# Performance work log

Measured on AMD Instinct MI355X. Metric: run time of the kernel, lower is better.

The kernel has to match this reference:

```python
import jax, jax.numpy as jnp
from jax import lax

D_MODEL = 2048
BATCH = 16
SEQ = 256
DEPTH = 2
DEC_BATCH = 2
DEC_SEQ = 1024
PAST_LEN = 256

GRID_W = 64
HEAD_DIM = 128
N_Q_HEADS = 8
N_KV_HEADS = 2
Q_PER_KV = N_Q_HEADS // N_KV_HEADS
ATT_WIDTH = N_Q_HEADS * HEAD_DIM
KV_WIDTH = N_KV_HEADS * HEAD_DIM
HG_HEADS = 8
HG_DK = 128
HG_DV = 128
HG_KW = HG_HEADS * HG_DK
HG_VW = HG_HEADS * HG_DV
IN_AB = ATT_WIDTH + 2 * KV_WIDTH + 3 * HG_KW + 2 * HG_VW
MIX_WIDTH = ATT_WIDTH + HG_VW
N_AB_LAYERS = (DEPTH + 1) // 2
N_C_LAYERS = DEPTH // 2
POOL_WINDOWS = (2, 4, 8, 16)
POOL_GROUP = D_MODEL // len(POOL_WINDOWS)
D_FF = 4 * D_MODEL
Q_BLOCK = 128
HG_CHUNK = 16
ROPE_THETA = 10000.0
ROPE_HALF = HEAD_DIM // 2
EPS = 1e-6
N_MOD = 6


def rmsnorm(x, gain):
    xf = x.astype(jnp.float32)
    y = xf * lax.rsqrt(jnp.mean(xf * xf, axis=-1, keepdims=True) + EPS)
    return (y * gain.astype(jnp.float32)).astype(x.dtype)


def adaln_params(cvec, w_ada_l, b_ada_l):
    m = jax.nn.silu(cvec) @ w_ada_l + b_ada_l
    return jnp.split(m[:, None, :], N_MOD, axis=-1)


def modulate(x, gain, shift, scale):
    return rmsnorm(x, gain) * (1 + scale) + shift


def axial_rope(x):
    T = x.shape[1]
    rows = T // GRID_W
    row = jnp.repeat(jnp.arange(rows), GRID_W).astype(jnp.float32)
    col = jnp.tile(jnp.arange(GRID_W), rows).astype(jnp.float32)
    inv = ROPE_THETA ** (-jnp.arange(0, ROPE_HALF, 2, dtype=jnp.float32) / ROPE_HALF)
    ar = row[:, None] * inv
    ac = col[:, None] * inv
    ang = jnp.concatenate([ar, ar, ac, ac], axis=-1)
    bshape = (1, T) + (1,) * (x.ndim - 3) + (HEAD_DIM,)
    cos = jnp.cos(ang).reshape(bshape)
    sin = jnp.sin(ang).reshape(bshape)
    xf = x.astype(jnp.float32)
    a, b, c, d = jnp.split(xf, 4, axis=-1)
    rot = jnp.concatenate([-b, a, -d, c], axis=-1)
    return (xf * cos + rot * sin).astype(x.dtype)


def attend(q, k, v):
    B, Tq = q.shape[0], q.shape[1]
    nb = Tq // Q_BLOCK
    qb = jnp.moveaxis(q.reshape(B, nb, Q_BLOCK, N_KV_HEADS, Q_PER_KV, HEAD_DIM), 1, 0)
    scale = HEAD_DIM ** -0.5

    def one_block(qblk):
        s = jnp.einsum('bqhgd,bkhd->bhgqk', qblk, k).astype(jnp.float32) * scale
        p = jax.nn.softmax(s, axis=-1)
        return jnp.einsum('bhgqk,bkhd->bqhgd', p.astype(v.dtype), v)

    out = lax.map(one_block, qb)
    return jnp.moveaxis(out, 0, 1).reshape(B, Tq, ATT_WIDTH)


def hgrn_scan(q, logf, k, i, s0):
    B, T, H, _ = q.shape
    N = T // HG_CHUNK
    r = lambda a: a.reshape(B, N, HG_CHUNK, H, a.shape[-1])
    q, logf, k, i = r(q), r(logf), r(k), r(i)
    b = jnp.cumsum(logf, axis=2)
    mask = jnp.tril(jnp.ones((HG_CHUNK, HG_CHUNK), dtype=bool))
    diff = b[:, :, :, None] - b[:, :, None]
    decay = jnp.exp(jnp.where(mask[None, None, :, :, None, None], diff, -jnp.inf))
    att = jnp.einsum('bnthd,bnshd,bntshd->bnhts', q, k, decay)
    o = jnp.einsum('bnhts,bnshe->bnthe', att, i)
    b_last = b[:, :, -1]
    dS = jnp.einsum('bnshd,bnshe->bnhde', k * jnp.exp(b_last[:, :, None] - b), i)
    a = jnp.exp(b_last)

    def step(S, xs):
        a_n, dS_n = xs
        return a_n[..., None] * S + dS_n, S

    s_fin, s_starts = lax.scan(step, s0, (jnp.swapaxes(a, 0, 1), jnp.swapaxes(dS, 0, 1)))
    s_starts = jnp.swapaxes(s_starts, 0, 1)
    o = o + jnp.einsum('bnthd,bnhde->bnthe', q * jnp.exp(b), s_starts)
    return o.reshape(B, T, H, i.shape[-1]), s_fin


def mixer_ab(h, w_in, w_out, q_gain, k_gain, o_gain, lb, ctx_k=None, ctx_v=None, s0_f=None, s0_b=None):
    B, T, _ = h.shape
    latent = ctx_k is not None
    sizes = [ATT_WIDTH, KV_WIDTH, KV_WIDTH, HG_KW, HG_KW, HG_KW, HG_VW, HG_VW]
    pts, acc = [], 0
    for s in sizes[:-1]:
        acc += s
        pts.append(acc)
    q, k, v, hq, zf, zb, hi, hg = jnp.split(h @ w_in, pts, axis=-1)
    q = rmsnorm(q.reshape(B, T, N_KV_HEADS, Q_PER_KV, HEAD_DIM), q_gain)
    k = rmsnorm(k.reshape(B, T, N_KV_HEADS, HEAD_DIM), k_gain)
    v = v.reshape(B, T, N_KV_HEADS, HEAD_DIM)
    new_k, new_v = k, v
    if latent:
        q = axial_rope(q)
        k = jnp.concatenate([axial_rope(k), ctx_k.astype(k.dtype)], axis=1)
        v = jnp.concatenate([v, ctx_v.astype(v.dtype)], axis=1)
    att = attend(q, k, v)
    kshape = (B, T, HG_HEADS, HG_DK)
    hq = jax.nn.silu(hq.astype(jnp.float32)).reshape(kshape)
    f_f = lb[0] + (1 - lb[0]) * jax.nn.sigmoid(zf.astype(jnp.float32).reshape(kshape))
    f_b = lb[1] + (1 - lb[1]) * jax.nn.sigmoid(zb.astype(jnp.float32).reshape(kshape))
    iv = hi.astype(jnp.float32).reshape(B, T, HG_HEADS, HG_DV)
    if s0_f is None:
        s0_f = jnp.zeros((B, HG_HEADS, HG_DK, HG_DV), jnp.float32)
        s0_b = jnp.zeros((B, HG_HEADS, HG_DK, HG_DV), jnp.float32)
    o_f, s_f = hgrn_scan(hq, jnp.log(f_f), 1 - f_f, iv, s0_f.astype(jnp.float32))
    fl = lambda a: a[:, ::-1]
    o_b, s_b = hgrn_scan(fl(hq), fl(jnp.log(f_b)), fl(1 - f_b), fl(iv), s0_b.astype(jnp.float32))
    o = o_f + fl(o_b)
    o = rmsnorm(o, o_gain).reshape(B, T, HG_VW) * jax.nn.silu(hg.astype(jnp.float32))
    out = jnp.concatenate([att, o.astype(att.dtype)], axis=-1) @ w_out
    return out, (new_k, new_v, s_f.astype(h.dtype), s_b.astype(h.dtype))


def pool_mixer(h, w_pool_l, scale_l):
    B, T, _ = h.shape
    hf = h.astype(jnp.float32)
    cs = jnp.concatenate([jnp.zeros((B, 1, D_MODEL), jnp.float32), jnp.cumsum(hf, axis=1)], axis=1)
    t = jnp.arange(T)
    outs = []
    for g, w in enumerate(POOL_WINDOWS):
        lo_c, hi_c = g * POOL_GROUP, (g + 1) * POOL_GROUP
        lo = jnp.clip(t - w // 2, 0, T)
        hi = jnp.clip(t + w - w // 2, 0, T)
        csg = cs[:, :, lo_c:hi_c]
        mean = (csg[:, hi] - csg[:, lo]) / (hi - lo).astype(jnp.float32)[None, :, None]
        pooled = (mean - hf[:, :, lo_c:hi_c]).astype(h.dtype)
        outs.append(pooled @ w_pool_l[g])
    return jnp.concatenate(outs, axis=-1) * scale_l


def mlp(h, w1, w2):
    return jnp.square(jax.nn.relu(h @ w1)) @ w2


def setup_inputs(seed: int = 0) -> dict:
    key = jax.random.key(seed)
    ks = jax.random.split(key, 24)
    f32 = jnp.float32
    nrm = lambda k, shape, s=1.0: jax.random.normal(k, shape, f32) * s
    return {
        "x_prompt": nrm(ks[0], (BATCH, SEQ, D_MODEL)),
        "x_sample": nrm(ks[1], (DEC_BATCH, DEC_SEQ, D_MODEL)),
        "cache_k": nrm(ks[2], (DEC_BATCH, N_AB_LAYERS, PAST_LEN, N_KV_HEADS, HEAD_DIM)),
        "cache_v": nrm(ks[3], (DEC_BATCH, N_AB_LAYERS, PAST_LEN, N_KV_HEADS, HEAD_DIM)),
        "state_hgrn_fwd": nrm(ks[4], (DEC_BATCH, N_AB_LAYERS, HG_HEADS, HG_DK, HG_DV), 0.5),
        "state_hgrn_bwd": nrm(ks[5], (DEC_BATCH, N_AB_LAYERS, HG_HEADS, HG_DK, HG_DV), 0.5),
        "c": nrm(ks[6], (DEC_BATCH, D_MODEL)),
        "c_ctx": nrm(ks[7], (D_MODEL,)),
        "w_ada": nrm(ks[8], (DEPTH, D_MODEL, N_MOD * D_MODEL), 0.5 * D_MODEL ** -0.5),
        "b_ada": nrm(ks[9], (DEPTH, N_MOD * D_MODEL), 0.01),
        "norm_mix": 1.0 + nrm(ks[10], (DEPTH, D_MODEL), 0.02),
        "norm_mlp": 1.0 + nrm(ks[11], (DEPTH, D_MODEL), 0.02),
        "w_in_ab": nrm(ks[12], (N_AB_LAYERS, D_MODEL, IN_AB), D_MODEL ** -0.5),
        "w_out_ab": nrm(ks[13], (N_AB_LAYERS, MIX_WIDTH, D_MODEL), MIX_WIDTH ** -0.5),
        "q_norm": 1.0 + nrm(ks[14], (N_AB_LAYERS, HEAD_DIM), 0.02),
        "k_norm": 1.0 + nrm(ks[15], (N_AB_LAYERS, HEAD_DIM), 0.02),
        "hg_norm": 1.0 + nrm(ks[16], (N_AB_LAYERS, HG_DV), 0.02),
        "lb_raw": nrm(ks[17], (2, DEPTH + 1, HG_KW), 0.5),
        "w_pool": nrm(ks[18], (N_C_LAYERS, len(POOL_WINDOWS), POOL_GROUP, POOL_GROUP), POOL_GROUP ** -0.5),
        "pool_scale": 1.0 + nrm(ks[19], (N_C_LAYERS, D_MODEL), 0.1),
        "w_mlp_in": nrm(ks[20], (DEPTH, D_MODEL, D_FF), D_MODEL ** -0.5),
        "w_mlp_out": nrm(ks[21], (DEPTH, D_FF, D_MODEL), D_FF ** -0.5),
        "final_norm": 1.0 + nrm(ks[22], (D_MODEL,), 0.02),
    }


def reference(x_prompt, x_sample, cache_k, cache_v, state_hgrn_fwd, state_hgrn_bwd, c, c_ctx,
              w_ada, b_ada, norm_mix, norm_mlp, w_in_ab, w_out_ab, q_norm, k_norm, hg_norm, lb_raw,
              w_pool, pool_scale, w_mlp_in, w_mlp_out, final_norm):
    lb_all = jnp.cumsum(jax.nn.softmax(lb_raw.astype(jnp.float32), axis=1), axis=1)

    def run_stream(x, cvec, ctx):
        states = []
        for l in range(DEPTH):
            sh1, sc1, g1, sh2, sc2, g2 = adaln_params(cvec, w_ada[l], b_ada[l])
            h = modulate(x, norm_mix[l], sh1, sc1)
            j = l // 2
            if l % 2 == 0:
                lb_l = lb_all[:, l].reshape(2, HG_HEADS, HG_DK)
                if ctx is None:
                    mix, st = mixer_ab(h, w_in_ab[j], w_out_ab[j], q_norm[j], k_norm[j], hg_norm[j], lb_l)
                else:
                    mix, st = mixer_ab(h, w_in_ab[j], w_out_ab[j], q_norm[j], k_norm[j], hg_norm[j], lb_l,
                                       ctx_k=ctx[0][:, j], ctx_v=ctx[1][:, j],
                                       s0_f=ctx[2][:, j], s0_b=ctx[3][:, j])
                states.append(st)
            else:
                mix = pool_mixer(h, w_pool[j], pool_scale[j])
            x = x + g1 * mix
            h = modulate(x, norm_mlp[l], sh2, sc2)
            x = x + g2 * mlp(h, w_mlp_in[l], w_mlp_out[l])
        return rmsnorm(x, final_norm), states

    y_prompt, st_p = run_stream(x_prompt, c_ctx[None, :], None)
    y_sample, _ = run_stream(x_sample, c, (cache_k, cache_v, state_hgrn_fwd, state_hgrn_bwd))

    new_k = jnp.stack([s[0] for s in st_p], axis=1)
    new_v = jnp.stack([s[1] for s in st_p], axis=1)
    new_s_fwd = jnp.stack([s[2] for s in st_p], axis=1)
    new_s_bwd = jnp.stack([s[3] for s in st_p], axis=1)
    return (y_prompt, y_sample, new_k, new_v, new_s_fwd, new_s_bwd)
```

## Files before the change

### kernel.hip

```cpp
#include <hip/hip_runtime.h>
#include <hip/hip_bf16.h>
#include <cstdio>
#include <cstdint>

#ifndef MK_PER_PHASE
#define MK_PER_PHASE 0
#endif

constexpr int DM = 2048, NTOK_P = 4096, NTOK_S = 2048, NTOK = 6144, SEQ_P = 256, SEQ_S = 1024, NB_P = 16, NB_S = 2, PAST = 256;
constexpr int IN_AB = 6656, DFF = 8192, NMODC = 12288;
constexpr int C_Q = 0, C_K = 1024, C_V = 1280, C_HQ = 1536, C_ZF = 2560, C_ZB = 3584, C_HI = 4608, C_HG = 5632;
constexpr float EPS = 1e-6f;

#define GAS __attribute__((address_space(1)))
#define LAS __attribute__((address_space(3)))
typedef unsigned short bf16_t;
typedef short bf16x8 __attribute__((ext_vector_type(8)));
typedef short s16x4 __attribute__((ext_vector_type(4)));
typedef float f32x4 __attribute__((ext_vector_type(4)));
typedef float f32x2 __attribute__((ext_vector_type(2)));
typedef float f32x16 __attribute__((ext_vector_type(16)));
typedef unsigned u32x4 __attribute__((ext_vector_type(4)));
typedef unsigned u32x2 __attribute__((ext_vector_type(2)));
typedef __bf16 bf16x2_t __attribute__((ext_vector_type(2)));
// ... 119 lines not shown
#undef PG8_SA
#undef PG8_SB
#undef PG8_STAGE
#undef PG8_LDA
#undef PG8_LDB
#undef PG8_MMA
#undef PG8_WAIT_V
#undef PG8_WAIT_L
#undef PG8_BAR
#undef PG8_SCHED
#undef PG8_AOFF
}
}

constexpr size_t MiB = 1u << 20;
constexpr size_t WS_CTL = 0, CTL_ZERO_BYTES = 64 * 1024;
constexpr size_t WS_MOD = 1 * MiB;
constexpr size_t WS_WIN = 2 * MiB;
constexpr size_t WS_WOUT = 28 * MiB;
constexpr size_t WS_WPOOL = 36 * MiB;
constexpr size_t WS_WM1 = 38 * MiB;
constexpr size_t WS_WM2 = 102 * MiB;
constexpr size_t WS_H = 166 * MiB;
constexpr size_t WS_ZB = 190 * MiB;
constexpr size_t WS_LF = 268 * MiB;
constexpr size_t WS_QN = 316 * MiB;
constexpr size_t WS_KP = 328 * MiB;
constexpr size_t WS_VP = 330 * MiB;
constexpr size_t WS_KS = 332 * MiB;
constexpr size_t WS_VS = 334 * MiB;
constexpr size_t WS_OF = 336 * MiB;
// ... 112 lines not shown
                    bf16_t* rowp = ZB + (size_t)(row0 + ai * 128 + m * 16) * IN_AB + colt + cl;
#pragma unroll
                    for (int bj = 0; bj < 2; ++bj) { f32x4 v0 = acc[ai][bj][m][0], v1 = acc[ai][bj][m][1];
                        if (act) {
#pragma unroll
                            for (int e = 0; e < 4; ++e) { v0[e] = siluf(v0[e]); v1[e] = siluf(v1[e]); } }
                        u32x4 w; w.x = cvtpk(v0[0], v0[1]); w.y = cvtpk(v0[2], v0[3]); w.z = cvtpk(v1[0], v1[1]); w.w = cvtpk(v1[2], v1[3]);
                        *(u32x4*)(rowp + bj * 128) = w; }
                }
        }
    }
};
struct EpiRes {
    static constexpr bool PERM = false;
    const float* baseP; const float* baseS; float* out; const float* gate; const float* pscale;
    __device__ __forceinline__ void operator()(const f32x4 (&acc)[2][2][4][2], const pg8::Unit& u, int wr, int wc, int fr, int fq) const {
        const int col0 = u.pn * 256 + wc * 32 + 4 * fq;
        const int cv = u.pm < 16 ? 0 : 1 + ((u.pm - 16) >> 2);
        const float* gp = gate + (size_t)cv * 2 * NMODC;
        const float* bp = u.pm < 16 ? baseP + (size_t)u.pm * 256 * DM : baseS + (size_t)(u.pm - 16) * 256 * DM;
        float* op = out + (size_t)u.pm * 256 * DM;
#pragma unroll
        for (int bj = 0; bj < 2; ++bj)
#pragma unroll
            for (int n = 0; n < 2; ++n) {
                const int col = col0 + bj * 128 + n * 16;
                f32x4 g4 = *(const f32x4*)(gp + col);
                if (pscale) g4 = g4 * *(const f32x4*)(pscale + col);
#pragma unroll
                for (int ai = 0; ai < 2; ++ai)
#pragma unroll
                    for (int m = 0; m < 4; ++m) { const size_t off = (size_t)(ai * 128 + wr * 64 + m * 16 + fr) * DM + col;
                        const f32x4 b = *(const f32x4*)(bp + off); *(f32x4*)(op + off) = b + g4 * acc[ai][bj][m][n]; }
            }
    }
};
struct EpiRelu2 {
    static constexpr bool PERM = true;
    bf16_t* U;
    __device__ __forceinline__ void operator()(const f32x4 (&acc)[2][2][4][2], const pg8::Unit& u, int wr, int wc, int fr, int fq) const {
        const int row0 = u.pm * 256 + wr * 64 + fr, col0 = u.pn * 256 + wc * 32 + 8 * fq;
#pragma unroll
        for (int ai = 0; ai < 2; ++ai)
#pragma unroll
            for (int m = 0; m < 4; ++m) { bf16_t* rowp = U + (size_t)(row0 + ai * 128 + m * 16) * DFF + col0;
#pragma unroll
                for (int bj = 0; bj < 2; ++bj) { f32x4 v0 = acc[ai][bj][m][0], v1 = acc[ai][bj][m][1];
#pragma unroll
                    for (int e = 0; e < 4; ++e) { const float a = fmaxf(v0[e], 0.f), b = fmaxf(v1[e], 0.f); v0[e] = a * a; v1[e] = b * b; }
                    u32x4 w; w.x = cvtpk(v0[0], v0[1]); w.y = cvtpk(v0[2], v0[3]); w.z = cvtpk(v1[0], v1[1]); w.w = cvtpk(v1[2], v1[3]);
                    *(u32x4*)(rowp + bj * 128) = w; } }
    }
};

__device__ __forceinline__ void p0_transpose_item(const float* W, int K, int N, bf16_t* WT, int row_off, LAS float* scr, int item, int lane) {
    const int nblk = N / 32, kb = item / nblk, nb = item % nblk, k0 = 64 * kb, n0 = 32 * nb;
#pragma unroll 8
    for (int i = 0; i < 32; ++i) { const int kk = 2 * i + (lane >> 5); scr[kk * 33 + (lane & 31)] = W[(size_t)(k0 + kk) * N + n0 + (lane & 31)]; }
    LDS_WAIT(); asm volatile("" ::: "memory");
    const int c = lane & 7;
#pragma unroll
    for (int j = 0; j < 4; ++j) { const int n = (lane >> 3) + 8 * j; const LAS float* s = scr + (8 * c) * 33 + n;
        u32x4 o; o.x = cvtpk(s[0 * 33], s[1 * 33]); o.y = cvtpk(s[2 * 33], s[3 * 33]); o.z = cvtpk(s[4 * 33], s[5 * 33]); o.w = cvtpk(s[6 * 33], s[7 * 33]);
        *(u32x4*)(WT + (size_t)(row_off + n0 + n) * K + k0 + 8 * c) = o; }
    LDS_WAIT(); asm volatile("" ::: "memory");
}
__device__ __forceinline__ void p0_ada_item(const Args& a, LAS unsigned char* lds, int wi, int tid) {
    LAS float* sc = (LAS float*)lds;
    LAS float* red = (LAS float*)(lds + 24576);
    const int l = wi >> 7, col0 = 96 * (wi & 127);
    for (int i = tid; i < 3 * 2048; i += 512) { const int v = i >> 11, k = i & 2047; const float x = v == 0 ? a.in[7][k] : a.in[6][(v - 1) * 2048 + k]; sc[i] = siluf(x); }
    __syncthreads();
    const int c4 = tid % 24, r = tid / 24;
    if (r < 21) {
        f32x4 a0 = {0.f, 0.f, 0.f, 0.f}, a1 = a0, a2 = a0;
        const float* wp = a.in[8] + (size_t)l * 2048 * NMODC + col0 + 4 * c4;
#pragma unroll 4
        for (int k = r; k < 2048; k += 21) { const f32x4 w = *(const f32x4*)(wp + (size_t)k * NMODC); a0 += w * sc[k]; a1 += w * sc[2048 + k]; a2 += w * sc[4096 + k]; }
        LAS float* rp = red + (r * 24 + c4) * 12;
        *(LAS f32x4*)rp = a0; *(LAS f32x4*)(rp + 4) = a1; *(LAS f32x4*)(rp + 8) = a2;
    }
    __syncthreads();
    if (tid < 288) { const int v = tid / 96, c = tid % 96; float s = 0.f;
        for (int rr = 0; rr < 21; ++rr) s += red[(rr * 24 + (c >> 2)) * 12 + v * 4 + (c & 3)];
        float* mod = (float*)(a.ws + WS_MOD);
        mod[(size_t)v * 2 * NMODC + l * NMODC + col0 + c] = s + a.in[9][l * NMODC + col0 + c]; }
    __syncthreads();
}

__device__ __forceinline__ void norm_rows_bf16(const Args& a, const float* xa  , const float* gain, int layer, int soff, bf16_t* H, int gw, int ngw, int lane) {
    const float* mod = (const float*)(a.ws + WS_MOD);
    for (int row = gw; row < NTOK; row += ngw) {
        const float* xr = xa ? xa + (size_t)row * DM : xin_row(a, row);
        const float* mp = mod + (size_t)cvec_of_row(row) * 2 * NMODC + layer * NMODC + soff;
        f32x4 v[8]; float ss = 0.f;
#pragma unroll
        for (int j = 0; j < 8; ++j) { v[j] = *(const f32x4*)(xr + 4 * (lane + 64 * j)); ss += v[j].x * v[j].x + v[j].y * v[j].y + v[j].z * v[j].z + v[j].w * v[j].w; }
        const float rstd = rsqrtf(wave_sum(ss) * (1.f / DM) + EPS);
#pragma unroll
        for (int j = 0; j < 8; ++j) { const int c = 4 * (lane + 64 * j);
            const f32x4 g = *(const f32x4*)(gain + c), sh = *(const f32x4*)(mp + c), sc = *(const f32x4*)(mp + 2048 + c);
            const f32x4 y = v[j] * rstd * g * (sc + 1.f) + sh;
            u32x2 w; w.x = cvtpk(y.x, y.y); w.y = cvtpk(y.z, y.w);
            *(u32x2*)(H + (size_t)row * DM + c) = w; }
// ... 4 lines not shown
    for (int row = gw; row < NTOK; row += ngw) {
        const float* xr = xa + (size_t)row * DM;
        const float* mp = mod + (size_t)cvec_of_row(row) * 2 * NMODC + layer * NMODC + (soff < 0 ? 0 : soff);
        f32x4 v[8]; float ss = 0.f;
#pragma unroll
        for (int j = 0; j < 8; ++j) { v[j] = *(const f32x4*)(xr + 4 * (lane + 64 * j)); ss += v[j].x * v[j].x + v[j].y * v[j].y + v[j].z * v[j].z + v[j].w * v[j].w; }
        const float rstd = rsqrtf(wave_sum(ss) * (1.f / DM) + EPS);
#pragma unroll
        for (int j = 0; j < 8; ++j) { const int c = 4 * (lane + 64 * j);
            const f32x4 g = *(const f32x4*)(gain + c);
            f32x4 y = v[j] * rstd * g;
            if (soff >= 0) { const f32x4 sh = *(const f32x4*)(mp + c), sc = *(const f32x4*)(mp + 2048 + c); y = y * (sc + 1.f) + sh; }
            *(f32x4*)(O + (size_t)row * DM + c) = y; }
    }
}
__device__ __forceinline__ void pool_items(const float* H3, bf16_t* P, int gw, int ngw, int lane) {
    for (int it = gw; it < NTOK * 8; it += ngw) {
        const int row = it >> 3, cb = it & 7, c = cb * 256 + lane * 4, g = cb >> 1, hw = 1 << g;
        int s0, T, t;
        if (row < NTOK_P) { s0 = row & ~255; T = SEQ_P; t = row & 255; } else { s0 = NTOK_P + ((row - NTOK_P) & ~1023); T = SEQ_S; t = (row - NTOK_P) & 1023; }
        const int lo = max(t - hw, 0), hi = min(t + hw, T);
        f32x4 s = {0.f, 0.f, 0.f, 0.f};
        for (int u = lo; u < hi; ++u) s += *(const f32x4*)(H3 + (size_t)(s0 + u) * DM + c);
        const f32x4 x = *(const f32x4*)(H3 + (size_t)row * DM + c);
        const f32x4 y = s * (1.f / (float)(hi - lo)) - x;
        u32x2 w; w.x = cvtpk(y.x, y.y); w.y = cvtpk(y.z, y.w);
        *(u32x2*)(P + (size_t)row * DM + c) = w;
    }
}

__device__ __forceinline__ void post_token(const Args& a, int row, int lane) {
    const bf16_t* ZB = (const bf16_t*)(a.ws + WS_ZB);
    bf16_t* QN = (bf16_t*)(a.ws + WS_QN);
    const bool samp = row >= NTOK_P;
    const int bb = samp ? (row - NTOK_P) >> 10 : row >> 8, t = samp ? (row - NTOK_P) & 1023 : row & 255;
    const int e0 = (lane & 31) * 4, hsel = lane >> 5;
    const int sect = e0 >> 5;
    float cs[4], sn[4];
    if (samp) {
        const float pos = (float)((sect < 2) ? (t >> 6) : (t & 63));
#pragma unroll
        for (int i = 0; i < 4; ++i) { const int j = (e0 + i) & 31; const float inv = exp2f(-(float)j * 0.41524101186092033f); const float ang = pos * inv; cs[i] = __cosf(ang); sn[i] = __sinf(ang); }
    }
// ... 306 lines not shown
  for (int r = 0; r < 16; ++r) rli[r] = __builtin_amdgcn_rcpf(li_l[crow(r, hi)]);
  bf16_t* Ow = Ob + (long)(wid * QBLK) * LDO;
#pragma unroll
  for (int r = 0; r < 16; ++r) { int orow = crow(r, hi);
    for (int d0 = 0; d0 < 4; ++d0) { const float v = o[d0][r] * rli[r]; Ow[(long)orow * LDO + d0 * 32 + r32] = (bf16_t)(cvtpk(v, v) & 0xffffu); } }
  __syncthreads();
#undef LD8
#undef SLOAD
#undef SWRITE
#undef SWAIT
#undef RESC
}
#undef SBAR
}

constexpr int N_PHASES = 16;
__global__ void __launch_bounds__(NWAVES * 64, 2) fwd_kernel(Args args) {
    extern __shared__ __attribute__((aligned(16))) unsigned char lds_raw[];
    LAS unsigned char* lds = (LAS unsigned char*)lds_raw;
    volatile LAS unsigned* MISC = (volatile LAS unsigned*)(lds + MISC_OFF);
    const int tid = threadIdx.x, lane = tid & 63, wave = __builtin_amdgcn_readfirstlane(tid >> 6);
    const int G = gridDim.x, bx = blockIdx.x;
    const int gw = bx * NWAVES + wave, NGW = G * NWAVES;
    unsigned char* ws = args.ws;
    gu32* ctl = (gu32*)(ws + WS_CTL);
    for (int u = tid; u < (LDS_BYTES - LDSCTL_OFF) / 4; u += NWAVES * 64) ((LAS unsigned*)(lds + LDSCTL_OFF))[u] = 0u;
    __syncthreads();
    XcdBarrier bar; bar.bar = (unsigned*)(ctl + CW_BAR); bar.x = 0; bar.st = nullptr;
    if (!MK_PER_PHASE) bar = xcd_barrier_post((unsigned*)(ctl + CW_BAR), MISC + 8);
    const int lo = args.ph_lo, hi = args.ph_hi;
#define IN(k) (lo <= (k) && (k) < hi)
#define SEAM(k) do { if (IN(k) && IN((k) + 1)) xcd_barrier(bar); } while (0)
    bf16_t* W_IN = (bf16_t*)(ws + WS_WIN); bf16_t* W_OUT = (bf16_t*)(ws + WS_WOUT); bf16_t* W_POOL = (bf16_t*)(ws + WS_WPOOL);
    bf16_t* W_M1 = (bf16_t*)(ws + WS_WM1); bf16_t* W_M2 = (bf16_t*)(ws + WS_WM2);
    bf16_t* Hb = (bf16_t*)(ws + WS_H); bf16_t* ZB = (bf16_t*)(ws + WS_ZB); float* LFb = (float*)(ws + WS_LF);
    bf16_t* A2 = (bf16_t*)(ws + WS_A2); float* XA = (float*)(ws + WS_XA); bf16_t* Ub = (bf16_t*)(ws + WS_U);
    const float* MOD = (const float*)(ws + WS_MOD);

    if (IN(0)) {
        for (int wi = bx; wi < 256; wi += G) p0_ada_item(args, lds, wi, tid);
        LAS float* scr = (LAS float*)(lds + wave * 16384);
        constexpr int I_IN = 32 * 208, I_OUT = 32 * 64, I_POOL = 8 * 16, I_M1 = 32 * 256, I_M2 = 128 * 64;
        constexpr int NITEMS = I_IN + I_OUT + 4 * I_POOL + 2 * I_M1 + 2 * I_M2;
        for (int it = gw; it < NITEMS; it += NGW) {
            int r = it;
            if (r < I_IN) { p0_transpose_item(args.in[12], 2048, IN_AB, W_IN, 0, scr, r, lane); continue; } r -= I_IN;
            if (r < I_OUT) { p0_transpose_item(args.in[13], 2048, 2048, W_OUT, 0, scr, r, lane); continue; } r -= I_OUT;
            if (r < 4 * I_POOL) { const int g = r / I_POOL; p0_transpose_item(args.in[18] + (size_t)g * 512 * 512, 512, 512, W_POOL, g * 512, scr, r % I_POOL, lane); continue; } r -= 4 * I_POOL;
            if (r < 2 * I_M1) { const int l = r / I_M1; p0_transpose_item(args.in[20] + (size_t)l * 2048 * DFF, 2048, DFF, W_M1 + (size_t)l * DFF * 2048, 0, scr, r % I_M1, lane); continue; } r -= 2 * I_M1;
            { const int l = r / I_M2; p0_transpose_item(args.in[21] + (size_t)l * DFF * 2048, DFF, 2048, W_M2 + (size_t)l * 2048 * DFF, 0, scr, r % I_M2, lane); }
        }
    }
    SEAM(0);
    if (IN(1)) norm_rows_bf16(args, nullptr, args.in[10], 0, 0, Hb, gw, NGW, lane);
    SEAM(1);
    if (IN(2)) { pg8::Gemm g{Hb, W_IN, NTOK, IN_AB, 2048, 2048, 2048, 0, 0}; pg8::StaticOrder S; S.init(NTOK, IN_AB, G, bx);
        EpiIn E{ZB, LFb, args.in[17]}; pg8::gemm_phase<EpiIn>(lds, g, S, E); }
    SEAM(2);
    if (IN(3)) {
        for (int row = gw; row < NTOK; row += NGW) post_token(args, row, lane);
        for (int it = gw; it < 1024; it += NGW) cache_item(args, it, lane);
        __syncthreads();
        for (int task = bx; task < 144; task += G) hgrn_task(args, lds, task, tid);
    }
    SEAM(3);
    if (IN(4)) {
        for (int u = bx; u < 192; u += G) {
            const bf16_t *Q, *K, *V; bf16_t* O; int seq;
            if (u < 64) { const int b = u >> 5, h = (u >> 2) & 7, qb = u & 3; const size_t row0 = NTOK_P + b * SEQ_S + qb * 256;
                Q = (const bf16_t*)(ws + WS_QN) + row0 * 1024 + h * 128; O = A2 + row0 * DM + h * 128;
                K = (const bf16_t*)(ws + WS_KS) + (size_t)(b * 2 + (h >> 2)) * 1280 * 128; V = (const bf16_t*)(ws + WS_VS) + (size_t)(b * 2 + (h >> 2)) * 1280 * 128; seq = 1280; }
            else { const int v = u - 64, b = v >> 3, h = v & 7; const size_t row0 = b * 256;
                Q = (const bf16_t*)(ws + WS_QN) + row0 * 1024 + h * 128; O = A2 + row0 * DM + h * 128;
                K = (const bf16_t*)(ws + WS_KP) + (size_t)(b * 2 + (h >> 2)) * 256 * 128; V = (const bf16_t*)(ws + WS_VP) + (size_t)(b * 2 + (h >> 2)) * 256 * 128; seq = 256; }
            att::attn_dense_body(Q, K, V, O, seq, (char*)lds_raw);
        }
        {
            const int nfree = G > 192 ? G - 192 : G, fb = G > 192 ? bx - 192 : bx;
            if (fb >= 0) for (int row = fb * NWAVES + wave; row < NTOK; row += nfree * NWAVES) combine_token(args, row, lane);
        }
    }
    SEAM(4);
    if (IN(5)) { pg8::Gemm g{A2, W_OUT, NTOK, DM, 2048, 2048, 2048, 0, 0}; pg8::StaticOrder S; S.init(NTOK, DM, G, bx);
        EpiRes E{args.in[0], args.in[1], XA, MOD + 2 * 2048, nullptr}; pg8::gemm_phase<EpiRes>(lds, g, S, E); }
    SEAM(5);
    if (IN(6)) norm_rows_bf16(args, XA, args.in[11], 0, 3 * 2048, Hb, gw, NGW, lane);
    SEAM(6);
    if (IN(7)) { pg8::Gemm g{Hb, W_M1, NTOK, DFF, 2048, 2048, 2048, 0, 0}; pg8::StaticOrder S; S.init(NTOK, DFF, G, bx);
        EpiRelu2 E{Ub}; pg8::gemm_phase<EpiRelu2>(lds, g, S, E); }
    SEAM(7);
    if (IN(8)) { pg8::Gemm g{Ub, W_M2, NTOK, DM, DFF, DFF, DFF, 0, 0}; pg8::StaticOrder S; S.init(NTOK, DM, G, bx);
        EpiRes E{XA, XA + (size_t)NTOK_P * DM, XA, MOD + 5 * 2048, nullptr}; pg8::gemm_phase<EpiRes>(lds, g, S, E); }
    SEAM(8);
    if (IN(9)) norm_rows_f32(args, XA, args.in[10] + 2048, 1, 0, LFb, gw, NGW, lane);
    SEAM(9);
    if (IN(10)) pool_items(LFb, Hb, gw, NGW, lane);
    SEAM(10);
    if (IN(11)) { pg8::Gemm g{Hb, W_POOL, NTOK, DM, 512, 2048, 512, 1, 512}; pg8::StaticOrder S; S.init(NTOK, DM, G, bx);
        EpiRes E{XA, XA + (size_t)NTOK_P * DM, XA, MOD + NMODC + 2 * 2048, args.in[19]}; pg8::gemm_phase<EpiRes>(lds, g, S, E); }
    SEAM(11);
    if (IN(12)) norm_rows_bf16(args, XA, args.in[11] + 2048, 1, 3 * 2048, Hb, gw, NGW, lane);
    SEAM(12);
    if (IN(13)) { pg8::Gemm g{Hb, W_M1 + (size_t)DFF * 2048, NTOK, DFF, 2048, 2048, 2048, 0, 0}; pg8::StaticOrder S; S.init(NTOK, DFF, G, bx);
        EpiRelu2 E{Ub}; pg8::gemm_phase<EpiRelu2>(lds, g, S, E); }
    SEAM(13);
    if (IN(14)) { pg8::Gemm g{Ub, W_M2 + (size_t)2048 * DFF, NTOK, DM, DFF, DFF, DFF, 0, 0}; pg8::StaticOrder S; S.init(NTOK, DM, G, bx);
        EpiRes E{XA, XA + (size_t)NTOK_P * DM, XA, MOD + NMODC + 5 * 2048, nullptr}; pg8::gemm_phase<EpiRes>(lds, g, S, E); }
    SEAM(14);
    if (IN(15)) norm_rows_f32(args, XA, args.in[22], 0, -1, args.out, gw, NGW, lane);
#undef IN
#undef SEAM
}

extern "C" void kernel_launch(void* const* d_in, const int* in_sizes, int n_in, void* d_out, int out_size, void* d_ws, size_t ws_size, hipStream_t stream) {
    static int grid = 0;
    if (grid == 0) {
        if (n_in != 23 || out_size != 18874368 || ws_size < WS_END) { fprintf(stderr, "kernel_launch: unexpected shapes (n_in %d out %d ws %zu)\n", n_in, out_size, ws_size); grid = -1; return; }
        int dev = 0, cus = 0;
        if (hipGetDevice(&dev) != hipSuccess || hipDeviceGetAttribute(&cus, hipDeviceAttributeMultiprocessorCount, dev) != hipSuccess) { grid = -1; return; }
        if (hipFuncSetAttribute((const void*)fwd_kernel, hipFuncAttributeMaxDynamicSharedMemorySize, LDS_BYTES) != hipSuccess) { fprintf(stderr, "kernel_launch: hipFuncSetAttribute failed\n"); grid = -1; return; }
        int per_cu = 0;
        if (hipOccupancyMaxActiveBlocksPerMultiprocessor(&per_cu, (const void*)fwd_kernel, NWAVES * 64, LDS_BYTES) != hipSuccess || per_cu < 1) fprintf(stderr, "kernel_launch: occupancy query says %d\n", per_cu);
        (void)hipGetLastError();
        grid = cus;
    }
    if (grid < 0) return;
    (void)hipMemsetAsync((char*)d_ws + WS_CTL, 0, CTL_ZERO_BYTES, stream);
    Args a{};
    for (int i = 0; i < 23; ++i) a.in[i] = (const float*)d_in[i];
    a.out = (float*)d_out; a.ws = (unsigned char*)d_ws;
#if MK_PER_PHASE
    for (int p = 0; p < N_PHASES; ++p) { a.ph_lo = p; a.ph_hi = p + 1; hipLaunchKernelGGL(fwd_kernel, dim3(grid), dim3(NWAVES * 64), LDS_BYTES, stream, a); }
#else
    a.ph_lo = 0; a.ph_hi = N_PHASES;
    hipLaunchKernelGGL(fwd_kernel, dim3(grid), dim3(NWAVES * 64), LDS_BYTES, stream, a);
#endif
}
```

Measured before the change: 1.570 ms.

## Fuse RMSNorm into GEMM epilogues and overlap weight transposes with idle phases

Residual epilogues now accumulate per-row sums of squares with atomics and write the modulated bf16 activation directly. The MLP-in epilogue applies the rstd scale and a precomputed shift·W bias, which removes three separate norm phases and their grid barriers. The pooling mixer becomes a tiled LDS kernel that normalises on the fly. The weight transposes and the second half of the adaLN projection are spread into idle workgroups of later phases instead of running serially in phase 0. The risks are atomic contention on the row-sum buffer and rounding differences, since the norm is now applied after the GEMM rather than before it.

```diff
diff --git a/kernel.hip b/kernel.hip
--- a/kernel.hip
+++ b/kernel.hip
@@ -7,6 +7,9 @@
 #define MK_PER_PHASE 0
 #endif
 
+#ifndef REP_PHASE
+#define REP_PHASE -1
+#endif
 constexpr int DM = 2048, NTOK_P = 4096, NTOK_S = 2048, NTOK = 6144, SEQ_P = 256, SEQ_S = 1024, NB_P = 16, NB_S = 2, PAST = 256;
 constexpr int IN_AB = 6656, DFF = 8192, NMODC = 12288;
 constexpr int C_Q = 0, C_K = 1024, C_V = 1280, C_HQ = 1536, C_ZF = 2560, C_ZB = 3584, C_HI = 4608, C_HG = 5632;
@@ -157,7 +160,9 @@
 }
 
 constexpr size_t MiB = 1u << 20;
-constexpr size_t WS_CTL = 0, CTL_ZERO_BYTES = 64 * 1024;
+constexpr size_t WS_CTL = 0, CTL_ZERO_BYTES = 384 * 1024;
+constexpr size_t WS_ROWSS = 64 * 1024;
+constexpr size_t WS_SW = 160 * 1024;
 constexpr size_t WS_MOD = 1 * MiB;
 constexpr size_t WS_WIN = 2 * MiB;
 constexpr size_t WS_WOUT = 28 * MiB;
@@ -300,12 +305,19 @@
 struct EpiRes {
     static constexpr bool PERM = false;
     const float* baseP; const float* baseS; float* out; const float* gate; const float* pscale;
+    bf16_t* XG; const float* ngain; const float* nsc;
+    float* rowss;
     __device__ __forceinline__ void operator()(const f32x4 (&acc)[2][2][4][2], const pg8::Unit& u, int wr, int wc, int fr, int fq) const {
         const int col0 = u.pn * 256 + wc * 32 + 4 * fq;
         const int cv = u.pm < 16 ? 0 : 1 + ((u.pm - 16) >> 2);
         const float* gp = gate + (size_t)cv * 2 * NMODC;
         const float* bp = u.pm < 16 ? baseP + (size_t)u.pm * 256 * DM : baseS + (size_t)(u.pm - 16) * 256 * DM;
         float* op = out + (size_t)u.pm * 256 * DM;
+        float ss[2][4];
+#pragma unroll
+        for (int ai = 0; ai < 2; ++ai)
+#pragma unroll
+            for (int m = 0; m < 4; ++m) ss[ai][m] = 0.f;
 #pragma unroll
         for (int bj = 0; bj < 2; ++bj)
 #pragma unroll
@@ -313,25 +325,41 @@
                 const int col = col0 + bj * 128 + n * 16;
                 f32x4 g4 = *(const f32x4*)(gp + col);
                 if (pscale) g4 = g4 * *(const f32x4*)(pscale + col);
+                f32x4 gm = {0.f, 0.f, 0.f, 0.f};
+                if (XG) gm = *(const f32x4*)(ngain + col) * (*(const f32x4*)(nsc + (size_t)cv * 2 * NMODC + col) + 1.f);
 #pragma unroll
                 for (int ai = 0; ai < 2; ++ai)
 #pragma unroll
                     for (int m = 0; m < 4; ++m) { const size_t off = (size_t)(ai * 128 + wr * 64 + m * 16 + fr) * DM + col;
-                        const f32x4 b = *(const f32x4*)(bp + off); *(f32x4*)(op + off) = b + g4 * acc[ai][bj][m][n]; }
+                        const f32x4 b = *(const f32x4*)(bp + off); const f32x4 x = b + g4 * acc[ai][bj][m][n]; *(f32x4*)(op + off) = x;
+                        ss[ai][m] += (x.x * x.x + x.y * x.y) + (x.z * x.z + x.w * x.w);
+                        if (XG) { const f32x4 y = x * gm; u32x2 w; w.x = cvtpk(y.x, y.y); w.y = cvtpk(y.z, y.w); *(u32x2*)(XG + (size_t)u.pm * 256 * DM + off) = w; } }
             }
+#pragma unroll
+        for (int ai = 0; ai < 2; ++ai)
+#pragma unroll
+            for (int m = 0; m < 4; ++m) { float s = ss[ai][m]; s += __shfl_xor(s, 16); s += __shfl_xor(s, 32);
+                if (fq == 0) atomicAdd(rowss + u.pm * 256 + ai * 128 + wr * 64 + m * 16 + fr, s); }
     }
 };
 struct EpiRelu2 {
     static constexpr bool PERM = true;
-    bf16_t* U;
+    bf16_t* U; const float* rowss; const float* sW;
     __device__ __forceinline__ void operator()(const f32x4 (&acc)[2][2][4][2], const pg8::Unit& u, int wr, int wc, int fr, int fq) const {
         const int row0 = u.pm * 256 + wr * 64 + fr, col0 = u.pn * 256 + wc * 32 + 8 * fq;
+        const int cv = u.pm < 16 ? 0 : 1 + ((u.pm - 16) >> 2);
+        f32x4 sw[2][2];
+#pragma unroll
+        for (int bj = 0; bj < 2; ++bj)
+#pragma unroll
+            for (int n = 0; n < 2; ++n) sw[bj][n] = *(const f32x4*)(sW + (size_t)cv * DFF + col0 + bj * 128 + 4 * n);
 #pragma unroll
         for (int ai = 0; ai < 2; ++ai)
 #pragma unroll
-            for (int m = 0; m < 4; ++m) { bf16_t* rowp = U + (size_t)(row0 + ai * 128 + m * 16) * DFF + col0;
-#pragma unroll
-                for (int bj = 0; bj < 2; ++bj) { f32x4 v0 = acc[ai][bj][m][0], v1 = acc[ai][bj][m][1];
+            for (int m = 0; m < 4; ++m) { const int row = row0 + ai * 128 + m * 16; bf16_t* rowp = U + (size_t)row * DFF + col0;
+                const float rs = rsqrtf(rowss[row] * (1.f / DM) + EPS);
+#pragma unroll
+                for (int bj = 0; bj < 2; ++bj) { f32x4 v0 = acc[ai][bj][m][0] * rs + sw[bj][0], v1 = acc[ai][bj][m][1] * rs + sw[bj][1];
 #pragma unroll
                     for (int e = 0; e < 4; ++e) { const float a = fmaxf(v0[e], 0.f), b = fmaxf(v1[e], 0.f); v0[e] = a * a; v1[e] = b * b; }
                     u32x4 w; w.x = cvtpk(v0[0], v0[1]); w.y = cvtpk(v0[2], v0[3]); w.z = cvtpk(v1[0], v1[1]); w.w = cvtpk(v1[2], v1[3]);
@@ -339,11 +367,21 @@
     }
 };
 
-__device__ __forceinline__ void p0_transpose_item(const float* W, int K, int N, bf16_t* WT, int row_off, LAS float* scr, int item, int lane) {
+__device__ __forceinline__ void p0_transpose_item(const float* W, int K, int N, bf16_t* WT, int row_off, LAS float* scr, int item, int lane, const float* shp = nullptr, float* sWp = nullptr) {
     const int nblk = N / 32, kb = item / nblk, nb = item % nblk, k0 = 64 * kb, n0 = 32 * nb;
 #pragma unroll 8
     for (int i = 0; i < 32; ++i) { const int kk = 2 * i + (lane >> 5); scr[kk * 33 + (lane & 31)] = W[(size_t)(k0 + kk) * N + n0 + (lane & 31)]; }
     LDS_WAIT(); asm volatile("" ::: "memory");
+    if (shp) {
+        const float h0 = shp[k0 + lane], h1 = shp[2 * NMODC + k0 + lane], h2 = shp[4 * NMODC + k0 + lane];
+        float s0 = 0.f, s1 = 0.f, s2 = 0.f; const int n = lane & 31;
+#pragma unroll 4
+        for (int k = 0; k < 64; ++k) { const float w = scr[k * 33 + n];
+            s0 += w * __builtin_bit_cast(float, __builtin_amdgcn_readlane(__builtin_bit_cast(int, h0), k));
+            s1 += w * __builtin_bit_cast(float, __builtin_amdgcn_readlane(__builtin_bit_cast(int, h1), k));
+            s2 += w * __builtin_bit_cast(float, __builtin_amdgcn_readlane(__builtin_bit_cast(int, h2), k)); }
+        if (lane < 32) { atomicAdd(sWp + n0 + n, s0); atomicAdd(sWp + DFF + n0 + n, s1); atomicAdd(sWp + 2 * DFF + n0 + n, s2); }
+    }
     const int c = lane & 7;
 #pragma unroll
     for (int j = 0; j < 4; ++j) { const int n = (lane >> 3) + 8 * j; const LAS float* s = scr + (8 * c) * 33 + n;
@@ -374,6 +412,24 @@
     __syncthreads();
 }
 
+constexpr int I_IN = 32 * 208, I_OUT = 32 * 64, I_POOL = 8 * 16, I_M1 = 32 * 256, I_M2 = 128 * 64;
+constexpr int R_IN = 0, R_OUT = R_IN + I_IN, R_M1_0 = R_OUT + I_OUT, R_M2_0 = R_M1_0 + I_M1, R_POOL = R_M2_0 + I_M2, R_M1_1 = R_POOL + 4 * I_POOL, R_M2_1 = R_M1_1 + I_M1, R_END = R_M2_1 + I_M2;
+__device__ __forceinline__ void transpose_dispatch(const Args& a, int it, LAS float* scr, int lane) {
+    unsigned char* ws = a.ws;
+    const float* MOD = (const float*)(ws + WS_MOD); float* SW = (float*)(ws + WS_SW);
+    if (it < R_OUT) { p0_transpose_item(a.in[12], 2048, IN_AB, (bf16_t*)(ws + WS_WIN), 0, scr, it - R_IN, lane); return; }
+    if (it < R_M1_0) { p0_transpose_item(a.in[13], 2048, 2048, (bf16_t*)(ws + WS_WOUT), 0, scr, it - R_OUT, lane); return; }
+    if (it < R_M2_0) { p0_transpose_item(a.in[20], 2048, DFF, (bf16_t*)(ws + WS_WM1), 0, scr, it - R_M1_0, lane, MOD + 3 * 2048, SW); return; }
+    if (it < R_POOL) { p0_transpose_item(a.in[21], DFF, 2048, (bf16_t*)(ws + WS_WM2), 0, scr, it - R_M2_0, lane); return; }
+    if (it < R_M1_1) { const int r = it - R_POOL, g = r / I_POOL; p0_transpose_item(a.in[18] + (size_t)g * 512 * 512, 512, 512, (bf16_t*)(ws + WS_WPOOL), g * 512, scr, r % I_POOL, lane); return; }
+    if (it < R_M2_1) { p0_transpose_item(a.in[20] + (size_t)2048 * DFF, 2048, DFF, (bf16_t*)(ws + WS_WM1) + (size_t)DFF * 2048, 0, scr, it - R_M1_1, lane, MOD + NMODC + 3 * 2048, SW + 3 * DFF); return; }
+    p0_transpose_item(a.in[21] + (size_t)DFF * 2048, DFF, 2048, (bf16_t*)(ws + WS_WM2) + (size_t)2048 * DFF, 0, scr, it - R_M2_1, lane);
+}
+__device__ __forceinline__ void bg_transposes(const Args& a, LAS unsigned char* lds, int lo, int hi, int w, int nw, int wave, int lane) {
+    LAS float* scr = (LAS float*)(lds + wave * 16384);
+    for (int it = lo + w; it < hi; it += nw) transpose_dispatch(a, it, scr, lane);
+}
+
 __device__ __forceinline__ void norm_rows_bf16(const Args& a, const float* xa  , const float* gain, int layer, int soff, bf16_t* H, int gw, int ngw, int lane) {
     const float* mod = (const float*)(a.ws + WS_MOD);
     for (int row = gw; row < NTOK; row += ngw) {
@@ -408,19 +464,45 @@
             *(f32x4*)(O + (size_t)row * DM + c) = y; }
     }
 }
-__device__ __forceinline__ void pool_items(const float* H3, bf16_t* P, int gw, int ngw, int lane) {
-    for (int it = gw; it < NTOK * 8; it += ngw) {
-        const int row = it >> 3, cb = it & 7, c = cb * 256 + lane * 4, g = cb >> 1, hw = 1 << g;
-        int s0, T, t;
-        if (row < NTOK_P) { s0 = row & ~255; T = SEQ_P; t = row & 255; } else { s0 = NTOK_P + ((row - NTOK_P) & ~1023); T = SEQ_S; t = (row - NTOK_P) & 1023; }
-        const int lo = max(t - hw, 0), hi = min(t + hw, T);
+template <int HW> __device__ __forceinline__ void pool_out(const LAS float* T, bf16_t* P, int row0, int t0, int Tseq, int cb, int tid) {
+    const int cq = tid & 63, tgp = tid >> 6;
+#pragma unroll
+    for (int j = 0; j < 8; ++j) { const int tl = tgp * 8 + j, t = t0 + tl;
         f32x4 s = {0.f, 0.f, 0.f, 0.f};
-        for (int u = lo; u < hi; ++u) s += *(const f32x4*)(H3 + (size_t)(s0 + u) * DM + c);
-        const f32x4 x = *(const f32x4*)(H3 + (size_t)row * DM + c);
+#pragma unroll
+        for (int d = -HW; d < HW; ++d) { const int u = t + d; const f32x4 v = *(const LAS f32x4*)(T + (tl + 8 + d) * 256 + cq * 4); if (u >= 0 && u < Tseq) s += v; }
+        const int lo = max(t - HW, 0), hi = min(t + HW, Tseq);
+        const f32x4 x = *(const LAS f32x4*)(T + (tl + 8) * 256 + cq * 4);
         const f32x4 y = s * (1.f / (float)(hi - lo)) - x;
         u32x2 w; w.x = cvtpk(y.x, y.y); w.y = cvtpk(y.z, y.w);
-        *(u32x2*)(P + (size_t)row * DM + c) = w;
-    }
+        *(u32x2*)(P + (size_t)(row0 + tl) * DM + cb * 256 + cq * 4) = w; }
+}
+__device__ __forceinline__ void pool_phase(const Args& a, LAS unsigned char* lds, const float* XA, const float* rowss, bf16_t* P, int bx, int G, int tid) {
+    LAS float* T = (LAS float*)lds;
+    const float* MOD = (const float*)(a.ws + WS_MOD);
+    const int lane = tid & 63, wave = tid >> 6;
+    for (int item = bx; item < 768; item += G) {
+        const int tt = item >> 3, cb = item & 7, g = cb >> 1, row0 = tt * 64;
+        int s0, Tseq;
+        if (row0 < NTOK_P) { s0 = row0 & ~255; Tseq = SEQ_P; } else { s0 = NTOK_P + ((row0 - NTOK_P) & ~1023); Tseq = SEQ_S; }
+        const int t0 = row0 - s0, c = cb * 256 + lane * 4;
+        const float* mp = MOD + (size_t)cvec_of_row(row0) * 2 * NMODC + NMODC;
+        const f32x4 gmul = *(const f32x4*)(a.in[10] + 2048 + c) * (*(const f32x4*)(mp + 2048 + c) + 1.f), sh = *(const f32x4*)(mp + c);
+        for (int rr = wave; rr < 80; rr += 8) { const int t = t0 - 8 + rr;
+            if (t >= 0 && t < Tseq) { const int row = s0 + t; const float rstd = rsqrtf(rowss[row] * (1.f / DM) + EPS);
+                const f32x4 x = *(const f32x4*)(XA + (size_t)row * DM + c);
+                *(LAS f32x4*)(T + rr * 256 + lane * 4) = x * rstd * gmul + sh; } }
+        __syncthreads();
+        switch (g) { case 0: pool_out<1>(T, P, row0, t0, Tseq, cb, tid); break; case 1: pool_out<2>(T, P, row0, t0, Tseq, cb, tid); break;
+                     case 2: pool_out<4>(T, P, row0, t0, Tseq, cb, tid); break; default: pool_out<8>(T, P, row0, t0, Tseq, cb, tid); break; }
+        __syncthreads();
+    }
+}
+__device__ __forceinline__ void final_rows(const float* XA, const float* rowss, const float* gain, float* O, int gw, int ngw, int lane) {
+    for (int row = gw; row < NTOK; row += ngw) { const float rstd = rsqrtf(rowss[row] * (1.f / DM) + EPS);
+#pragma unroll
+        for (int j = 0; j < 8; ++j) { const int c = 4 * (lane + 64 * j);
+            *(f32x4*)(O + (size_t)row * DM + c) = *(const f32x4*)(XA + (size_t)row * DM + c) * rstd * *(const f32x4*)(gain + c); } }
 }
 
 __device__ __forceinline__ void post_token(const Args& a, int row, int lane) {
@@ -757,7 +839,7 @@
 #undef SBAR
 }
 
-constexpr int N_PHASES = 16;
+constexpr int N_PHASES = 13;
 __global__ void __launch_bounds__(NWAVES * 64, 2) fwd_kernel(Args args) {
     extern __shared__ __attribute__((aligned(16))) unsigned char lds_raw[];
     LAS unsigned char* lds = (LAS unsigned char*)lds_raw;
@@ -765,8 +847,7 @@
     const int tid = threadIdx.x, lane = tid & 63, wave = __builtin_amdgcn_readfirstlane(tid >> 6);
     const int G = gridDim.x, bx = blockIdx.x;
     const int gw = bx * NWAVES + wave, NGW = G * NWAVES;
-    unsigned char* ws = args.ws;
-    gu32* ctl = (gu32*)(ws + WS_CTL);
+    gu32* ctl = (gu32*)(args.ws + WS_CTL);
     for (int u = tid; u < (LDS_BYTES - LDSCTL_OFF) / 4; u += NWAVES * 64) ((LAS unsigned*)(lds + LDSCTL_OFF))[u] = 0u;
     __syncthreads();
     XcdBarrier bar; bar.bar = (unsigned*)(ctl + CW_BAR); bar.x = 0; bar.st = nullptr;
@@ -774,48 +855,52 @@
     const int lo = args.ph_lo, hi = args.ph_hi;
 #define IN(k) (lo <= (k) && (k) < hi)
 #define SEAM(k) do { if (IN(k) && IN((k) + 1)) xcd_barrier(bar); } while (0)
-    bf16_t* W_IN = (bf16_t*)(ws + WS_WIN); bf16_t* W_OUT = (bf16_t*)(ws + WS_WOUT); bf16_t* W_POOL = (bf16_t*)(ws + WS_WPOOL);
-    bf16_t* W_M1 = (bf16_t*)(ws + WS_WM1); bf16_t* W_M2 = (bf16_t*)(ws + WS_WM2);
-    bf16_t* Hb = (bf16_t*)(ws + WS_H); bf16_t* ZB = (bf16_t*)(ws + WS_ZB); float* LFb = (float*)(ws + WS_LF);
-    bf16_t* A2 = (bf16_t*)(ws + WS_A2); float* XA = (float*)(ws + WS_XA); bf16_t* Ub = (bf16_t*)(ws + WS_U);
-    const float* MOD = (const float*)(ws + WS_MOD);
+#define W_IN ((bf16_t*)(args.ws + WS_WIN))
+#define W_OUT ((bf16_t*)(args.ws + WS_WOUT))
+#define W_POOL ((bf16_t*)(args.ws + WS_WPOOL))
+#define W_M1 ((bf16_t*)(args.ws + WS_WM1))
+#define W_M2 ((bf16_t*)(args.ws + WS_WM2))
+#define Hb ((bf16_t*)(args.ws + WS_H))
+#define ZB ((bf16_t*)(args.ws + WS_ZB))
+#define LFb ((float*)(args.ws + WS_LF))
+#define A2 ((bf16_t*)(args.ws + WS_A2))
+#define XA ((float*)(args.ws + WS_XA))
+#define Ub ((bf16_t*)(args.ws + WS_U))
+#define MOD ((const float*)(args.ws + WS_MOD))
+#define ROWSS ((float*)(args.ws + WS_ROWSS))
+#define SW ((float*)(args.ws + WS_SW))
+#define IDLE_FIRST(nwg) (((nwg) % G) ? ((nwg) % G) : 0)
 
     if (IN(0)) {
-        for (int wi = bx; wi < 256; wi += G) p0_ada_item(args, lds, wi, tid);
-        LAS float* scr = (LAS float*)(lds + wave * 16384);
-        constexpr int I_IN = 32 * 208, I_OUT = 32 * 64, I_POOL = 8 * 16, I_M1 = 32 * 256, I_M2 = 128 * 64;
-        constexpr int NITEMS = I_IN + I_OUT + 4 * I_POOL + 2 * I_M1 + 2 * I_M2;
-        for (int it = gw; it < NITEMS; it += NGW) {
-            int r = it;
-            if (r < I_IN) { p0_transpose_item(args.in[12], 2048, IN_AB, W_IN, 0, scr, r, lane); continue; } r -= I_IN;
-            if (r < I_OUT) { p0_transpose_item(args.in[13], 2048, 2048, W_OUT, 0, scr, r, lane); continue; } r -= I_OUT;
-            if (r < 4 * I_POOL) { const int g = r / I_POOL; p0_transpose_item(args.in[18] + (size_t)g * 512 * 512, 512, 512, W_POOL, g * 512, scr, r % I_POOL, lane); continue; } r -= 4 * I_POOL;
-            if (r < 2 * I_M1) { const int l = r / I_M1; p0_transpose_item(args.in[20] + (size_t)l * 2048 * DFF, 2048, DFF, W_M1 + (size_t)l * DFF * 2048, 0, scr, r % I_M1, lane); continue; } r -= 2 * I_M1;
-            { const int l = r / I_M2; p0_transpose_item(args.in[21] + (size_t)l * DFF * 2048, DFF, 2048, W_M2 + (size_t)l * 2048 * DFF, 0, scr, r % I_M2, lane); }
-        }
+        const int hG = G / 2;
+        if (bx < hG) { for (int wi = bx; wi < 128; wi += hG) p0_ada_item(args, lds, wi, tid); }
+        else bg_transposes(args, lds, R_IN, R_OUT, (bx - hG) * NWAVES + wave, (G - hG) * NWAVES, wave, lane);
     }
     SEAM(0);
     if (IN(1)) norm_rows_bf16(args, nullptr, args.in[10], 0, 0, Hb, gw, NGW, lane);
     SEAM(1);
     if (IN(2)) { pg8::Gemm g{Hb, W_IN, NTOK, IN_AB, 2048, 2048, 2048, 0, 0}; pg8::StaticOrder S; S.init(NTOK, IN_AB, G, bx);
-        EpiIn E{ZB, LFb, args.in[17]}; pg8::gemm_phase<EpiIn>(lds, g, S, E); }
+        EpiIn E{ZB, LFb, args.in[17]}; pg8::gemm_phase<EpiIn>(lds, g, S, E);
+        const int f = IDLE_FIRST(624); if (bx >= f) bg_transposes(args, lds, R_OUT, R_M2_0, (bx - f) * NWAVES + wave, (G - f) * NWAVES, wave, lane); }
     SEAM(2);
     if (IN(3)) {
         for (int row = gw; row < NTOK; row += NGW) post_token(args, row, lane);
         for (int it = gw; it < 1024; it += NGW) cache_item(args, it, lane);
         __syncthreads();
         for (int task = bx; task < 144; task += G) hgrn_task(args, lds, task, tid);
+        if (G > 144) { if (bx >= 144) bg_transposes(args, lds, R_M2_0, R_POOL, (bx - 144) * NWAVES + wave, (G - 144) * NWAVES, wave, lane); }
+        else bg_transposes(args, lds, R_M2_0, R_POOL, gw, NGW, wave, lane);
     }
     SEAM(3);
     if (IN(4)) {
         for (int u = bx; u < 192; u += G) {
             const bf16_t *Q, *K, *V; bf16_t* O; int seq;
             if (u < 64) { const int b = u >> 5, h = (u >> 2) & 7, qb = u & 3; const size_t row0 = NTOK_P + b * SEQ_S + qb * 256;
-                Q = (const bf16_t*)(ws + WS_QN) + row0 * 1024 + h * 128; O = A2 + row0 * DM + h * 128;
-                K = (const bf16_t*)(ws + WS_KS) + (size_t)(b * 2 + (h >> 2)) * 1280 * 128; V = (const bf16_t*)(ws + WS_VS) + (size_t)(b * 2 + (h >> 2)) * 1280 * 128; seq = 1280; }
+                Q = (const bf16_t*)(args.ws + WS_QN) + row0 * 1024 + h * 128; O = A2 + row0 * DM + h * 128;
+                K = (const bf16_t*)(args.ws + WS_KS) + (size_t)(b * 2 + (h >> 2)) * 1280 * 128; V = (const bf16_t*)(args.ws + WS_VS) + (size_t)(b * 2 + (h >> 2)) * 1280 * 128; seq = 1280; }
             else { const int v = u - 64, b = v >> 3, h = v & 7; const size_t row0 = b * 256;
-                Q = (const bf16_t*)(ws + WS_QN) + row0 * 1024 + h * 128; O = A2 + row0 * DM + h * 128;
-                K = (const bf16_t*)(ws + WS_KP) + (size_t)(b * 2 + (h >> 2)) * 256 * 128; V = (const bf16_t*)(ws + WS_VP) + (size_t)(b * 2 + (h >> 2)) * 256 * 128; seq = 256; }
+                Q = (const bf16_t*)(args.ws + WS_QN) + row0 * 1024 + h * 128; O = A2 + row0 * DM + h * 128;
+                K = (const bf16_t*)(args.ws + WS_KP) + (size_t)(b * 2 + (h >> 2)) * 256 * 128; V = (const bf16_t*)(args.ws + WS_VP) + (size_t)(b * 2 + (h >> 2)) * 256 * 128; seq = 256; }
             att::attn_dense_body(Q, K, V, O, seq, (char*)lds_raw);
         }
         {
@@ -825,34 +910,45 @@
     }
     SEAM(4);
     if (IN(5)) { pg8::Gemm g{A2, W_OUT, NTOK, DM, 2048, 2048, 2048, 0, 0}; pg8::StaticOrder S; S.init(NTOK, DM, G, bx);
-        EpiRes E{args.in[0], args.in[1], XA, MOD + 2 * 2048, nullptr}; pg8::gemm_phase<EpiRes>(lds, g, S, E); }
+        EpiRes E{args.in[0], args.in[1], XA, MOD + 2 * 2048, nullptr, Hb, args.in[11], MOD + 4 * 2048, ROWSS}; pg8::gemm_phase<EpiRes>(lds, g, S, E);
+        const int f = IDLE_FIRST(192); if (bx >= f) for (int wi = 128 + (bx - f); wi < 256; wi += G - f) p0_ada_item(args, lds, wi, tid); }
     SEAM(5);
-    if (IN(6)) norm_rows_bf16(args, XA, args.in[11], 0, 3 * 2048, Hb, gw, NGW, lane);
+    if (IN(6)) { pg8::Gemm g{Hb, W_M1, NTOK, DFF, 2048, 2048, 2048, 0, 0}; pg8::StaticOrder S; S.init(NTOK, DFF, G, bx);
+        EpiRelu2 E{Ub, ROWSS, SW}; pg8::gemm_phase<EpiRelu2>(lds, g, S, E); }
     SEAM(6);
-    if (IN(7)) { pg8::Gemm g{Hb, W_M1, NTOK, DFF, 2048, 2048, 2048, 0, 0}; pg8::StaticOrder S; S.init(NTOK, DFF, G, bx);
-        EpiRelu2 E{Ub}; pg8::gemm_phase<EpiRelu2>(lds, g, S, E); }
+    if (IN(7)) { pg8::Gemm g{Ub, W_M2, NTOK, DM, DFF, DFF, DFF, 0, 0}; pg8::StaticOrder S; S.init(NTOK, DM, G, bx);
+        EpiRes E{XA, XA + (size_t)NTOK_P * DM, XA, MOD + 5 * 2048, nullptr, nullptr, nullptr, nullptr, ROWSS + NTOK}; pg8::gemm_phase<EpiRes>(lds, g, S, E);
+        const int f = IDLE_FIRST(192); if (bx >= f) bg_transposes(args, lds, R_POOL, R_END, (bx - f) * NWAVES + wave, (G - f) * NWAVES, wave, lane); }
     SEAM(7);
-    if (IN(8)) { pg8::Gemm g{Ub, W_M2, NTOK, DM, DFF, DFF, DFF, 0, 0}; pg8::StaticOrder S; S.init(NTOK, DM, G, bx);
-        EpiRes E{XA, XA + (size_t)NTOK_P * DM, XA, MOD + 5 * 2048, nullptr}; pg8::gemm_phase<EpiRes>(lds, g, S, E); }
+    if (IN(8)) pool_phase(args, lds, XA, ROWSS + NTOK, Hb, bx, G, tid);
     SEAM(8);
-    if (IN(9)) norm_rows_f32(args, XA, args.in[10] + 2048, 1, 0, LFb, gw, NGW, lane);
+    if (IN(9)) { pg8::Gemm g{Hb, W_POOL, NTOK, DM, 512, 2048, 512, 1, 512}; pg8::StaticOrder S; S.init(NTOK, DM, G, bx);
+        EpiRes E{XA, XA + (size_t)NTOK_P * DM, XA, MOD + NMODC + 2 * 2048, args.in[19], A2, args.in[11] + 2048, MOD + NMODC + 4 * 2048, ROWSS + 2 * NTOK}; pg8::gemm_phase<EpiRes>(lds, g, S, E); }
     SEAM(9);
-    if (IN(10)) pool_items(LFb, Hb, gw, NGW, lane);
+    if (IN(10)) { pg8::Gemm g{A2, W_M1 + (size_t)DFF * 2048, NTOK, DFF, 2048, 2048, 2048, 0, 0}; pg8::StaticOrder S; S.init(NTOK, DFF, G, bx);
+        EpiRelu2 E{Ub, ROWSS + 2 * NTOK, SW + 3 * DFF}; pg8::gemm_phase<EpiRelu2>(lds, g, S, E); }
     SEAM(10);
-    if (IN(11)) { pg8::Gemm g{Hb, W_POOL, NTOK, DM, 512, 2048, 512, 1, 512}; pg8::StaticOrder S; S.init(NTOK, DM, G, bx);
-        EpiRes E{XA, XA + (size_t)NTOK_P * DM, XA, MOD + NMODC + 2 * 2048, args.in[19]}; pg8::gemm_phase<EpiRes>(lds, g, S, E); }
+    if (IN(11)) { pg8::Gemm g{Ub, W_M2 + (size_t)2048 * DFF, NTOK, DM, DFF, DFF, DFF, 0, 0}; pg8::StaticOrder S; S.init(NTOK, DM, G, bx);
+        EpiRes E{XA, XA + (size_t)NTOK_P * DM, XA, MOD + NMODC + 5 * 2048, nullptr, nullptr, nullptr, nullptr, ROWSS + 3 * NTOK}; pg8::gemm_phase<EpiRes>(lds, g, S, E); }
     SEAM(11);
-    if (IN(12)) norm_rows_bf16(args, XA, args.in[11] + 2048, 1, 3 * 2048, Hb, gw, NGW, lane);
-    SEAM(12);
-    if (IN(13)) { pg8::Gemm g{Hb, W_M1 + (size_t)DFF * 2048, NTOK, DFF, 2048, 2048, 2048, 0, 0}; pg8::StaticOrder S; S.init(NTOK, DFF, G, bx);
-        EpiRelu2 E{Ub}; pg8::gemm_phase<EpiRelu2>(lds, g, S, E); }
-    SEAM(13);
-    if (IN(14)) { pg8::Gemm g{Ub, W_M2 + (size_t)2048 * DFF, NTOK, DM, DFF, DFF, DFF, 0, 0}; pg8::StaticOrder S; S.init(NTOK, DM, G, bx);
-        EpiRes E{XA, XA + (size_t)NTOK_P * DM, XA, MOD + NMODC + 5 * 2048, nullptr}; pg8::gemm_phase<EpiRes>(lds, g, S, E); }
-    SEAM(14);
-    if (IN(15)) norm_rows_f32(args, XA, args.in[22], 0, -1, args.out, gw, NGW, lane);
+    if (IN(12)) final_rows(XA, ROWSS + 3 * NTOK, args.in[22], args.out, gw, NGW, lane);
 #undef IN
 #undef SEAM
+#undef IDLE_FIRST
+#undef W_IN
+#undef W_OUT
+#undef W_POOL
+#undef W_M1
+#undef W_M2
+#undef Hb
+#undef ZB
+#undef LFb
+#undef A2
+#undef XA
+#undef Ub
+#undef MOD
+#undef ROWSS
+#undef SW
 }
 
 extern "C" void kernel_launch(void* const* d_in, const int* in_sizes, int n_in, void* d_out, int out_size, void* d_ws, size_t ws_size, hipStream_t stream) {
@@ -873,7 +969,8 @@
     for (int i = 0; i < 23; ++i) a.in[i] = (const float*)d_in[i];
     a.out = (float*)d_out; a.ws = (unsigned char*)d_ws;
 #if MK_PER_PHASE
-    for (int p = 0; p < N_PHASES; ++p) { a.ph_lo = p; a.ph_hi = p + 1; hipLaunchKernelGGL(fwd_kernel, dim3(grid), dim3(NWAVES * 64), LDS_BYTES, stream, a); }
+    for (int p = 0; p < N_PHASES; ++p) { a.ph_lo = p; a.ph_hi = p + 1; hipLaunchKernelGGL(fwd_kernel, dim3(grid), dim3(NWAVES * 64), LDS_BYTES, stream, a);
+        if (p == REP_PHASE) hipLaunchKernelGGL(fwd_kernel, dim3(grid), dim3(NWAVES * 64), LDS_BYTES, stream, a); }
 #else
     a.ph_lo = 0; a.ph_hi = N_PHASES;
     hipLaunchKernelGGL(fwd_kernel, dim3(grid), dim3(NWAVES * 64), LDS_BYTES, stream, a);
```

Result: faster. 1.387 ms (-11.7%).
